# Kernel optimization log

Hardware: AMD Instinct MI355X
Metric: run time of the kernel (lower is better)

## Reference

```python
"""Two-layer interleaved hybrid streaming-encoder trunk.

Layer i uses token mixer (i mod 2):
  mixer 0 = LFM2-style short gated convolution: y = W_out(B * dwconv3(C * V)),
            with [B | C | V] = x @ W_in (one combined input projection).
  mixer 1 = Conformer convolution module: pointwise D->2D + GLU -> causal
            depthwise conv (width 31) -> LayerNorm over channels -> swish ->
            pointwise D->D.
Every layer: x += mixer(RMSNorm(x)); x += SwiGLU(RMSNorm(x)). Final RMSNorm.
All convolutions are causal (left-padded), hence chunk-causal.

Input  x: (BATCH, SEQ, D_MODEL) float32
Output  : (BATCH, SEQ, D_MODEL)
"""
import jax, jax.numpy as jnp
from jax import lax

D_MODEL = 1024
BATCH = 8
SEQ = 4096
DEPTH = 2

N_MIXERS = 2
N_A = (DEPTH + 1) // 2
N_B = DEPTH // 2
SHORT_CONV_WIDTH = 3
CONFORMER_CONV_WIDTH = 31
D_FF = ((8 * D_MODEL // 3 + 255) // 256) * 256
RMS_EPS = 1e-6
LN_EPS = 1e-5


def rms_norm(x, g):
    xf = x.astype(jnp.float32)
    y = xf * lax.rsqrt(jnp.mean(xf * xf, axis=-1, keepdims=True) + RMS_EPS)
    return (y * g.astype(jnp.float32)).astype(x.dtype)


def layer_norm(x, g, b):
    xf = x.astype(jnp.float32)
    mu = jnp.mean(xf, axis=-1, keepdims=True)
    var = jnp.mean(jnp.square(xf - mu), axis=-1, keepdims=True)
    y = (xf - mu) * lax.rsqrt(var + LN_EPS)
    return (y * g.astype(jnp.float32) + b.astype(jnp.float32)).astype(x.dtype)


def causal_depthwise_conv(x, w):
    k = w.shape[0]
    return lax.conv_general_dilated(
        x, w[:, None, :].astype(x.dtype), window_strides=(1,),
        padding=[(k - 1, 0)], dimension_numbers=("NWC", "WIO", "NWC"),
        feature_group_count=x.shape[-1])


def short_gated_conv(h, w_in, w_conv, w_out):
    bcv = jnp.einsum("bsd,de->bse", h, w_in)
    gate_b, gate_c, v = jnp.split(bcv, 3, axis=-1)
    y = gate_b * causal_depthwise_conv(gate_c * v, w_conv)
    return jnp.einsum("bsd,de->bse", y, w_out)


def conformer_conv_module(h, w_pw1, b_pw1, w_dw, b_dw, ln_g, ln_b, w_pw2, b_pw2):
    u = jnp.einsum("bsd,de->bse", h, w_pw1) + b_pw1
    a, g = jnp.split(u, 2, axis=-1)
    u = a * jax.nn.sigmoid(g)
    u = causal_depthwise_conv(u, w_dw) + b_dw
    u = jax.nn.silu(layer_norm(u, ln_g, ln_b))
    return jnp.einsum("bsd,de->bse", u, w_pw2) + b_pw2


def swiglu(h, w_gate, w_up, w_down):
    gu = jax.nn.silu(jnp.einsum("bsd,df->bsf", h, w_gate)) * jnp.einsum("bsd,df->bsf", h, w_up)
    return jnp.einsum("bsf,fd->bsd", gu, w_down)


def setup_inputs(seed: int = 0) -> dict:
    key = jax.random.key(seed)
    ks = jax.random.split(key, 24)
    D, F = D_MODEL, D_FF
    nrm = lambda k, shape, fan_in: jax.random.normal(k, shape, jnp.float32) * (fan_in ** -0.5)
    gain = lambda k, shape: 1.0 + 0.02 * jax.random.normal(k, shape, jnp.float32)
    small = lambda k, shape: 0.02 * jax.random.normal(k, shape, jnp.float32)
    return {
        "x": jax.random.normal(ks[0], (BATCH, SEQ, D), jnp.float32),
        "a_norm": gain(ks[1], (N_A, D)),
        "a_w_in": nrm(ks[2], (N_A, D, 3 * D), D),
        "a_conv": nrm(ks[3], (N_A, SHORT_CONV_WIDTH, D), SHORT_CONV_WIDTH),
        "a_w_out": nrm(ks[4], (N_A, D, D), D),
        "b_norm": gain(ks[5], (N_B, D)),
        "b_w_pw1": nrm(ks[6], (N_B, D, 2 * D), D),
        "b_b_pw1": small(ks[7], (N_B, 2 * D)),
        "b_conv": nrm(ks[8], (N_B, CONFORMER_CONV_WIDTH, D), CONFORMER_CONV_WIDTH),
        "b_b_conv": small(ks[9], (N_B, D)),
        "b_ln_g": gain(ks[10], (N_B, D)),
        "b_ln_b": small(ks[11], (N_B, D)),
        "b_w_pw2": nrm(ks[12], (N_B, D, D), D),
        "b_b_pw2": small(ks[13], (N_B, D)),
        "ffn_norm": gain(ks[14], (DEPTH, D)),
        "ffn_w_gate": nrm(ks[15], (DEPTH, D, F), D),
        "ffn_w_up": nrm(ks[16], (DEPTH, D, F), D),
        "ffn_w_down": nrm(ks[17], (DEPTH, F, D), F),
        "final_norm": gain(ks[18], (D,)),
    }


def reference(x, a_norm, a_w_in, a_conv, a_w_out,
              b_norm, b_w_pw1, b_b_pw1, b_conv, b_b_conv, b_ln_g, b_ln_b, b_w_pw2, b_b_pw2,
              ffn_norm, ffn_w_gate, ffn_w_up, ffn_w_down, final_norm):
    h = x
    for i in range(DEPTH):
        j = i // N_MIXERS
        if i % N_MIXERS == 0:
            h = h + short_gated_conv(rms_norm(h, a_norm[j]), a_w_in[j], a_conv[j], a_w_out[j])
        else:
            h = h + conformer_conv_module(
                rms_norm(h, b_norm[j]), b_w_pw1[j], b_b_pw1[j], b_conv[j], b_b_conv[j],
                b_ln_g[j], b_ln_b[j], b_w_pw2[j], b_b_pw2[j])
        h = h + swiglu(rms_norm(h, ffn_norm[i]), ffn_w_gate[i], ffn_w_up[i], ffn_w_down[i])
    return rms_norm(h, final_norm)
```

## Files before the change

kernel.hip:

```cpp
#include <hip/hip_runtime.h>
#include <hip/hip_cooperative_groups.h>
#include <cstdio>
#include <cstdint>
namespace cg = cooperative_groups;
#ifndef MK_PER_PHASE
#define MK_PER_PHASE 1
#endif
namespace pg8 {
#define PG8_LAS __attribute__((address_space(3)))
typedef unsigned short bf16_t;
typedef short bf16x8 __attribute__((ext_vector_type(8)));
typedef float f32x4 __attribute__((ext_vector_type(4)));
typedef unsigned u32x4 __attribute__((ext_vector_type(4)));
constexpr int BM = 256, BK = 64, HALF = 128, HTB = HALF * BK * 2  , STAGE_BYTES = 8 * HTB, NXCD = 8, WGM = 8;

__host__ __device__ __forceinline__ int lds_byte(int r, int c) { const int st = (r >> 4) * 2 + (c >> 5), rr = r & 15, cc = c & 31, ob = rr * 64 + cc * 2; return st * 1024 + (ob ^ (((ob >> 9) & 1) << 5)); }
__host__ __device__ __forceinline__ void stage_rc(int b, int& R, int& C) { const int st = b / 1024, sb = b % 1024, swz = sb ^ (((sb >> 9) & 1) << 5); R = (st >> 1) * 16 + swz / 64; C = (st & 1) * 32 + (swz % 64) / 2; }
__host__ __device__ __forceinline__ int perm32(int rho) { const int n = rho >> 4, i = rho & 15; return 8 * (i >> 2) + 4 * n + (i & 3); }

struct Unit { int pm, pn; };
struct Gemm { const bf16_t* A; const bf16_t* Bt; int M, N, K; };

struct StaticOrder {
    int nM, nN, nwg, G, c;
    __host__ __device__ void init(int M, int N, int G_, int c_) { nM = M / BM; nN = N / BM; nwg = nM * nN; G = G_; c = c_; }
    __host__ __device__ bool next(int i, Unit& u) const {
        const long L = (long)i * G + c; if (L >= nwg) return false;
        int wgid = (int)L; { const int q = nwg / NXCD, r = nwg % NXCD, xcd = wgid % NXCD, off = wgid / NXCD; wgid = (xcd < r ? xcd * (q + 1) : r * (q + 1) + (xcd - r) * q) + off; }
        const int nig = WGM * nN, gid = wgid / nig, fm = gid * WGM, gsz = (nM - fm) < WGM ? (nM - fm) : WGM;
        u.pm = fm + ((wgid % nig) % gsz); u.pn = (wgid % nig) / gsz; return true;
    }
    __device__ __forceinline__ void a_ready(const Unit&) const {}
    __device__ __forceinline__ void done(const Unit&) const {}
};

__device__ __forceinline__ unsigned cvt_pk_bf16(float lo, float hi) { unsigned r; asm volatile("v_cvt_pk_bf16_f32 %0, %1, %2" : "=v"(r) : "v"(lo), "v"(hi)); return r; }
typedef float f32x2 __attribute__((ext_vector_type(2)));
__device__ __forceinline__ float sigmoid_f(float x) { return __builtin_amdgcn_rcpf(1.0f + __builtin_amdgcn_exp2f(-1.4426950408889634f * x)); }
constexpr int NSTAT = 16;
__device__ __forceinline__ void load_rscale(const float* stats, int row0, int fq, float (&rs)[2][4]) {
#pragma unroll
    for (int ai = 0; ai < 2; ++ai)
#pragma unroll
        for (int m = 0; m < 4; ++m) {
            const f32x4 p = *(const f32x4*)(stats + (size_t)(row0 + ai * HALF + m * 16) * NSTAT + fq * 4);
            float s = (p[0] + p[1]) + (p[2] + p[3]); s += __shfl_xor(s, 16); s += __shfl_xor(s, 32);
            rs[ai][m] = 1.0f / sqrtf(s * (1.0f / 1024.0f) + 1e-6f);
        }
}
__device__ __forceinline__ u32x4 pack8(const f32x4 v0, const f32x4 v1) { u32x4 w; w.x = cvt_pk_bf16(v0[0], v0[1]); w.y = cvt_pk_bf16(v0[2], v0[3]); w.z = cvt_pk_bf16(v1[0], v1[1]); w.w = cvt_pk_bf16(v1[2], v1[3]); return w; }
template <int MODE> struct EpiPair {
    static constexpr bool PERM = true, AFTER_DRAIN = false;
    bf16_t* O; int ldc; bf16_t* O2; const float* stats; const float* bias;
    __device__ __forceinline__ void operator()(const f32x4 (&acc)[2][2][4][2], const Unit& u, int wr, int wc, int fr, int fq) const {
        const int row0 = u.pm * BM + wr * 64 + fr, cw = wc * 32 + 8 * fq;
        float rs[2][4]; load_rscale(stats, row0, fq, rs);
        if (MODE == 2 && u.pn >= 8) {
#pragma unroll
            for (int ai = 0; ai < 2; ++ai)
#pragma unroll
                for (int m = 0; m < 4; ++m) { const float r = rs[ai][m]; bf16_t* rowp = O2 + (size_t)(row0 + ai * HALF + m * 16) * 1024 + (u.pn - 8) * BM + cw;
#pragma unroll
                    for (int bj = 0; bj < 2; ++bj) *(u32x4*)(rowp + bj * HALF) = pack8(acc[ai][bj][m][0] * r, acc[ai][bj][m][1] * r); }
            return;
        }
        f32x4 bp[2], bq[2];
#pragma unroll
        for (int n = 0; n < 2; ++n) { bp[n] = (f32x4){0.f, 0.f, 0.f, 0.f}; bq[n] = bp[n]; if (MODE == 1) { bp[n] = *(const f32x4*)(bias + u.pn * HALF + cw + 4 * n); bq[n] = *(const f32x4*)(bias + 1024 + u.pn * HALF + cw + 4 * n); } }
#pragma unroll
        for (int ai = 0; ai < 2; ++ai)
#pragma unroll
            for (int m = 0; m < 4; ++m) { const float r = rs[ai][m]; bf16_t* rowp = O + (size_t)(row0 + ai * HALF + m * 16) * ldc + u.pn * HALF + cw;
                f32x4 o[2];
#pragma unroll
                for (int n = 0; n < 2; ++n) { const f32x4 p = acc[ai][0][m][n] * r + bp[n], q = acc[ai][1][m][n] * r + bq[n];
#pragma unroll
                    for (int e = 0; e < 4; ++e) {
                        if (MODE == 0) o[n][e] = p[e] * sigmoid_f(p[e]) * q[e];
                        else if (MODE == 1) o[n][e] = p[e] * sigmoid_f(q[e]);
                        else o[n][e] = p[e] * q[e]; } }
                *(u32x4*)rowp = pack8(o[0], o[1]); }
    }
};
struct EpiRes {
    static constexpr bool PERM = true, AFTER_DRAIN = false;
    const float* base; float* out; bf16_t* hb; float* stats; const float* bias;
    __device__ __forceinline__ void operator()(const f32x4 (&acc)[2][2][4][2], const Unit& u, int wr, int wc, int fr, int fq) const {
        const int row0 = u.pm * BM + wr * 64 + fr, col0 = u.pn * BM + wc * 32 + 8 * fq;
        f32x4 bv[2][2];
#pragma unroll
        for (int bj = 0; bj < 2; ++bj)
#pragma unroll
            for (int n = 0; n < 2; ++n) bv[bj][n] = bias ? *(const f32x4*)(bias + col0 + bj * HALF + 4 * n) : (f32x4){0.f, 0.f, 0.f, 0.f};
#pragma unroll
        for (int ai = 0; ai < 2; ++ai)
#pragma unroll
            for (int m = 0; m < 4; ++m) { const int row = row0 + ai * HALF + m * 16; const size_t off = (size_t)row * 1024 + col0; float ss = 0.f;
#pragma unroll
                for (int bj = 0; bj < 2; ++bj) {
                    const f32x4 b0 = *(const f32x4*)(base + off + bj * HALF), b1 = *(const f32x4*)(base + off + bj * HALF + 4);
                    const f32x4 v0 = b0 + acc[ai][bj][m][0] + bv[bj][0], v1 = b1 + acc[ai][bj][m][1] + bv[bj][1];
                    *(f32x4*)(out + off + bj * HALF) = v0; *(f32x4*)(out + off + bj * HALF + 4) = v1;
                    ss += (v0[0] * v0[0] + v0[1] * v0[1]) + (v0[2] * v0[2] + v0[3] * v0[3]) + (v1[0] * v1[0] + v1[1] * v1[1]) + (v1[2] * v1[2] + v1[3] * v1[3]);
                    if (hb) *(u32x4*)(hb + off + bj * HALF) = pack8(v0, v1); }
                if (stats) { ss += __shfl_xor(ss, 16); ss += __shfl_xor(ss, 32); if (fq == 0) stats[(size_t)row * NSTAT + u.pn * 4 + wc] = ss; } }
    }
};
template <class Epi, class Sched, bool ALIGN_EPI = false, bool SP2 = false>
__device__ __forceinline__ void gemm_phase(PG8_LAS unsigned char* lds, const Gemm g, const Sched& S, const Epi& E) {
    const int tid = threadIdx.x, wid = __builtin_amdgcn_readfirstlane(tid >> 6), lane = tid & 63, wr = wid >> 2, wc = wid & 3, fr = lane & 15, fq = lane >> 4;
    const int K = g.K, nt = K / BK;
    unsigned voffA[2], voffB[2];
#pragma unroll
    for (int i = 0; i < 2; ++i) { int R, C; stage_rc(tid * 16 + i * 8192, R, C); const int Rb = Epi::PERM ? ((R & ~31) + perm32(R & 31)) : R;
        voffA[i] = (unsigned)(R * K + C) * 2u; voffB[i] = (unsigned)(Rb * K + C) * 2u; }
    const size_t kstep = (size_t)(BK * 2);
    const size_t hstep = (size_t)HALF * K * 2;
    const size_t tstep = 2 * hstep;
    const unsigned ldsw = (unsigned)wid * 1024u;
    const int aoff = lds_byte(wr * 64 + fr, fq * 8), boff = lds_byte(wc * 32 + fr, fq * 8);
#define PG8_SA(b, h) (((b) * 2 + (h)) * HTB)
#define PG8_SB(b, h) ((4 + (b) * 2 + (h)) * HTB)
#define PG8_STAGE(bufoff, gbase, voff) do { _Pragma("unroll") for (int _i = 0; _i < 2; ++_i) \
        __builtin_amdgcn_global_load_lds((const unsigned*)((const char*)(gbase) + (voff)[_i]), (PG8_LAS unsigned*)(lds + (bufoff) + ldsw + _i * 8192), 16, 0, 0); } while (0)
#define PG8_LDA(dst, b, h) do { _Pragma("unroll") for (int m = 0; m < 4; ++m) _Pragma("unroll") for (int k = 0; k < 2; ++k) dst[m][k] = *(const PG8_LAS bf16x8*)(lds + PG8_SA(b, h) + aoff + m * 2048 + k * 1024); } while (0)
#define PG8_LDB(dst, b, h) do { _Pragma("unroll") for (int n = 0; n < 2; ++n) _Pragma("unroll") for (int k = 0; k < 2; ++k) dst[n][k] = *(const PG8_LAS bf16x8*)(lds + PG8_SB(b, h) + boff + n * 2048 + k * 1024); } while (0)
#define PG8_MMA(ai, bj, At, Bt) do { __builtin_amdgcn_s_setprio(1); _Pragma("unroll") for (int m = 0; m < 4; ++m) _Pragma("unroll") for (int n = 0; n < 2; ++n) _Pragma("unroll") for (int k = 0; k < 2; ++k) \
        acc[ai][bj][m][n] = __builtin_amdgcn_mfma_f32_16x16x32_bf16(Bt[n][k], At[m][k], acc[ai][bj][m][n], 0, 0, 0); __builtin_amdgcn_s_setprio(0); } while (0)
#define PG8_WAIT_V(n) asm volatile("s_waitcnt vmcnt(" #n ")" ::: "memory")
#define PG8_WAIT_L(n) asm volatile("s_waitcnt lgkmcnt(" #n ")" ::: "memory")
#define PG8_BAR __builtin_amdgcn_s_barrier()
#define PG8_SCHED __builtin_amdgcn_sched_barrier(0)
    Unit cur, nxt; int ui = 0;
    if (!S.next(0, cur)) return;
    f32x4 acc[2][2][4][2];
#pragma unroll
    for (int a = 0; a < 2; ++a)
#pragma unroll
        for (int b = 0; b < 2; ++b)
#pragma unroll
            for (int m = 0; m < 4; ++m)
#pragma unroll
                for (int n = 0; n < 2; ++n) acc[a][b][m][n] = (f32x4){0.f, 0.f, 0.f, 0.f};
    bf16x8 At[4][2], B0[2][2], B1[2][2];
    const char* cA = (const char*)g.A + (size_t)cur.pm * tstep; const char* cB = (const char*)g.Bt + (size_t)cur.pn * tstep;
    S.a_ready(cur);
    if constexpr (SP2) {
        PG8_STAGE(PG8_SB(0, 0), cB, voffB); PG8_STAGE(PG8_SB(0, 1), cB + hstep, voffB); PG8_STAGE(PG8_SA(0, 0), cA, voffA); PG8_STAGE(PG8_SA(0, 1), cA + hstep, voffA);
        if (wr == 1) PG8_BAR;
        PG8_WAIT_V(2); PG8_BAR;
        PG8_STAGE(PG8_SB(1, 0), cB + kstep, voffB); PG8_STAGE(PG8_SA(1, 0), cA + kstep, voffA); PG8_STAGE(PG8_SB(1, 1), cB + hstep + kstep, voffB);
        PG8_WAIT_V(6); PG8_BAR;
    } else {
        PG8_STAGE(PG8_SB(0, 0), cB, voffB); PG8_STAGE(PG8_SA(0, 0), cA, voffA); PG8_STAGE(PG8_SB(0, 1), cB + hstep, voffB); PG8_STAGE(PG8_SA(0, 1), cA + hstep, voffA);
        if (wr == 1) PG8_BAR;
        PG8_WAIT_V(4); PG8_BAR;
        PG8_STAGE(PG8_SB(1, 0), cB + kstep, voffB); PG8_STAGE(PG8_SA(1, 0), cA + kstep, voffA); PG8_STAGE(PG8_SB(1, 1), cB + hstep + kstep, voffB);
        PG8_WAIT_V(6); PG8_BAR;
    }
    for (;;) {
        const bool has_next = S.next(ui + 1, nxt);
        const char* nA = has_next ? (const char*)g.A + (size_t)nxt.pm * tstep : cA; const char* nB = has_next ? (const char*)g.Bt + (size_t)nxt.pn * tstep : cB;
        for (int t = 0; t < nt; t += 2) {
            const bool last = (t == nt - 2);
            const char* a1 = cA + (size_t)(t + 1) * kstep;
            const char* a2 = last ? nA : cA + (size_t)(t + 2) * kstep; const char* b2 = last ? nB : cB + (size_t)(t + 2) * kstep;
            const char* a3 = a2 + kstep; const char* b3 = b2 + kstep;
            if (last && has_next) S.a_ready(nxt);
            if constexpr (SP2) {
            PG8_LDB(B0, 0, 0); PG8_LDB(B1, 0, 1); PG8_SCHED; PG8_LDA(At, 0, 0); PG8_STAGE(PG8_SA(1, 1), a1 + hstep, voffA);
            PG8_WAIT_V(8); PG8_WAIT_L(0); PG8_BAR; PG8_MMA(0, 0, At, B0); PG8_MMA(0, 1, At, B1); PG8_BAR; PG8_SCHED;
            PG8_LDA(At, 0, 1); PG8_STAGE(PG8_SB(0, 0), b2, voffB); PG8_STAGE(PG8_SB(0, 1), b2 + hstep, voffB); PG8_STAGE(PG8_SA(0, 0), a2, voffA);
            PG8_WAIT_V(8); PG8_WAIT_L(0); PG8_BAR; PG8_MMA(1, 0, At, B0); PG8_MMA(1, 1, At, B1); PG8_BAR; PG8_SCHED;
            PG8_LDB(B0, 1, 0); PG8_LDB(B1, 1, 1); PG8_SCHED; PG8_LDA(At, 1, 0); PG8_STAGE(PG8_SA(0, 1), a2 + hstep, voffA);
            PG8_WAIT_V(8); PG8_WAIT_L(0); PG8_BAR; PG8_MMA(0, 0, At, B0); PG8_MMA(0, 1, At, B1); PG8_BAR; PG8_SCHED;
            PG8_LDA(At, 1, 1); PG8_STAGE(PG8_SB(1, 0), b3, voffB); PG8_STAGE(PG8_SB(1, 1), b3 + hstep, voffB); PG8_STAGE(PG8_SA(1, 0), a3, voffA);
            PG8_WAIT_V(8); PG8_WAIT_L(0); PG8_BAR; PG8_MMA(1, 0, At, B0); PG8_MMA(1, 1, At, B1); PG8_BAR; PG8_SCHED;
            } else {
            PG8_LDB(B0, 0, 0); PG8_SCHED; PG8_LDA(At, 0, 0); PG8_STAGE(PG8_SA(1, 1), a1 + hstep, voffA);
            PG8_WAIT_L(8); PG8_BAR; PG8_WAIT_L(0); PG8_MMA(0, 0, At, B0); PG8_BAR; PG8_SCHED;
            PG8_LDB(B1, 0, 1); PG8_STAGE(PG8_SB(0, 0), b2, voffB);
            PG8_BAR; PG8_WAIT_L(0); PG8_MMA(0, 1, At, B1); PG8_BAR;
            PG8_LDA(At, 0, 1); PG8_STAGE(PG8_SA(0, 0), a2, voffA);
            PG8_BAR; PG8_WAIT_L(0); PG8_MMA(1, 0, At, B0); PG8_BAR; PG8_SCHED;
            PG8_STAGE(PG8_SB(0, 1), b2 + hstep, voffB);
            PG8_WAIT_V(6); PG8_BAR; PG8_MMA(1, 1, At, B1); PG8_BAR;
            PG8_LDB(B0, 1, 0); PG8_SCHED; PG8_LDA(At, 1, 0); PG8_STAGE(PG8_SA(0, 1), a2 + hstep, voffA);
            PG8_WAIT_L(8); PG8_BAR; PG8_WAIT_L(0); PG8_MMA(0, 0, At, B0); PG8_BAR; PG8_SCHED;
            PG8_LDB(B1, 1, 1); PG8_STAGE(PG8_SB(1, 0), b3, voffB);
            PG8_BAR; PG8_WAIT_L(0); PG8_MMA(0, 1, At, B1); PG8_BAR;
            PG8_LDA(At, 1, 1); PG8_STAGE(PG8_SA(1, 0), a3, voffA);
            PG8_BAR; PG8_WAIT_L(0); PG8_MMA(1, 0, At, B0); PG8_BAR; PG8_SCHED;
            PG8_STAGE(PG8_SB(1, 1), b3 + hstep, voffB);
            PG8_WAIT_V(6); PG8_BAR; PG8_MMA(1, 1, At, B1); PG8_BAR;
            }
        }
        if constexpr (ALIGN_EPI) { if (wr == 0) PG8_BAR; }
        if constexpr (!Epi::AFTER_DRAIN) { E(acc, cur, wr, wc, fr, fq); S.done(cur); }
        if (!has_next) break;
#pragma unroll
        for (int a = 0; a < 2; ++a)
#pragma unroll
            for (int b = 0; b < 2; ++b)
#pragma unroll
                for (int m = 0; m < 4; ++m)
#pragma unroll
                    for (int n = 0; n < 2; ++n) acc[a][b][m][n] = (f32x4){0.f, 0.f, 0.f, 0.f};
        cur = nxt; cA = nA; cB = nB; ++ui;
        if constexpr (ALIGN_EPI) { if (wr == 1) PG8_BAR; }
    }
    PG8_WAIT_V(0);
    if constexpr (!ALIGN_EPI) { if (wr == 0) PG8_BAR; }
    PG8_BAR;
    if constexpr (Epi::AFTER_DRAIN) { E.fused(acc, cur, wr, wc, fr, fq, lds, wid, lane); S.done(cur); }
#undef PG8_SA
#undef PG8_SB
#undef PG8_STAGE
#undef PG8_LDA
#undef PG8_LDB
#undef PG8_MMA
#undef PG8_WAIT_V
#undef PG8_WAIT_L
#undef PG8_BAR
#undef PG8_SCHED
}
}

constexpr int NWAVES = 8, NTHR = NWAVES * 64;
constexpr int BATCH = 8, SEQ = 4096, D = 1024, FF = 2816, M = BATCH * SEQ;
constexpr int KCONF = 31;
constexpr float RMS_EPS = 1e-6f, LN_EPS = 1e-5f;
constexpr int NPHASE = 12;
constexpr size_t MiB = 1u << 20;
constexpr size_t WS_STATS = 1 * MiB;
constexpr size_t WS_WIN = 4 * MiB, WS_WOUT = 10 * MiB, WS_PW1 = 12 * MiB, WS_PW2 = 16 * MiB;
constexpr size_t WS_WGU0 = 18 * MiB, WS_WGU1 = 29 * MiB, WS_WDN0 = 40 * MiB, WS_WDN1 = 46 * MiB;
constexpr size_t WS_XB = 64 * MiB;
constexpr size_t WS_H = 128 * MiB;
constexpr size_t WS_BG = 256 * MiB, WS_CV = 320 * MiB, WS_Y = 384 * MiB;
constexpr size_t WS_GU = 256 * MiB;
constexpr size_t WS_END = 448 * MiB;
static_assert(WS_WDN1 + (size_t)D * FF * 2 <= WS_XB && WS_WGU0 + (size_t)2 * FF * D * 2 <= WS_WGU1 && WS_WDN0 + (size_t)D * FF * 2 <= WS_WDN1 && WS_GU + (size_t)M * FF * 2 <= WS_END, "d_ws map");
constexpr int RING_BYTES = 131072;
constexpr int LDS_BYTES = 147456;

#define GAS __attribute__((address_space(1)))
#define LAS __attribute__((address_space(3)))
typedef unsigned short bf16;
typedef unsigned v4u __attribute__((ext_vector_type(4)));
typedef unsigned v2u __attribute__((ext_vector_type(2)));
typedef float f32x4 __attribute__((ext_vector_type(4)));
typedef float f32x2 __attribute__((ext_vector_type(2)));
#define LDS_WAIT() asm volatile("s_waitcnt lgkmcnt(0)" ::: "memory")
__device__ __forceinline__ unsigned f2bf(float f) { unsigned u = __builtin_bit_cast(unsigned, f); return (u + 0x7fffu + ((u >> 16) & 1u)) >> 16; }
__device__ __forceinline__ unsigned pk2(float lo, float hi) { return f2bf(lo) | (f2bf(hi) << 16); }
__device__ __forceinline__ float bf_lo(unsigned u) { return __builtin_bit_cast(float, u << 16); }
__device__ __forceinline__ float bf_hi(unsigned u) { return __builtin_bit_cast(float, u & 0xffff0000u); }
__device__ __forceinline__ float wave_sum(float v) {
#pragma unroll
    for (int o = 1; o < 64; o <<= 1) v += __shfl_xor(v, o);
    return v;
}
__device__ __forceinline__ float sigm(float x) { return __builtin_amdgcn_rcpf(1.0f + __builtin_amdgcn_exp2f(-1.4426950408889634f * x)); }

__device__ __forceinline__ void p0_transpose_item(const float* W, int K, int N, const float* gain, bf16* WT, int kb, int n0, int drow0, LAS float* scr, int lane) {
    const int k0 = 64 * kb;
#pragma unroll 8
    for (int i = 0; i < 32; ++i) { const int kk = 2 * i + (lane >> 5); scr[kk * 33 + (lane & 31)] = W[(size_t)(k0 + kk) * N + n0 + (lane & 31)]; }
    LDS_WAIT(); asm volatile("" ::: "memory");
    const int c = lane & 7;
    float gk[8];
#pragma unroll
    for (int e = 0; e < 8; ++e) gk[e] = gain ? gain[k0 + 8 * c + e] : 1.0f;
#pragma unroll
    for (int j = 0; j < 4; ++j) { const int n = (lane >> 3) + 8 * j; const LAS float* s = scr + (8 * c) * 33 + n;
        v4u o; o.x = pk2(s[0 * 33] * gk[0], s[1 * 33] * gk[1]); o.y = pk2(s[2 * 33] * gk[2], s[3 * 33] * gk[3]); o.z = pk2(s[4 * 33] * gk[4], s[5 * 33] * gk[5]); o.w = pk2(s[6 * 33] * gk[6], s[7 * 33] * gk[7]);
        *(GAS v4u*)(WT + (size_t)(drow0 + n) * K + k0 + 8 * c) = o; }
    LDS_WAIT(); asm volatile("" ::: "memory");
}
__device__ __forceinline__ int inter128(int j, int h) { return 256 * (j >> 7) + 128 * h + (j & 127); }

struct Args { const float* in[19]; float* out; unsigned char* ws; int ph_lo, ph_hi; };

__global__ void __launch_bounds__(NTHR, 2) trunk_fwd(Args args) {
    extern __shared__ __attribute__((aligned(16))) unsigned char lds_raw[];
    LAS unsigned char* lds = (LAS unsigned char*)lds_raw;
    const int tid = threadIdx.x, lane = tid & 63, wave = __builtin_amdgcn_readfirstlane(tid >> 6);
    const int G = gridDim.x, bid = blockIdx.x;
    unsigned char* ws = args.ws;
    const float* x = args.in[0];
    const float *a_norm = args.in[1], *a_w_in = args.in[2], *a_conv = args.in[3], *a_w_out = args.in[4];
    const float *b_norm = args.in[5], *b_w_pw1 = args.in[6], *b_b_pw1 = args.in[7], *b_conv = args.in[8], *b_b_conv = args.in[9], *b_ln_g = args.in[10], *b_ln_b = args.in[11], *b_w_pw2 = args.in[12], *b_b_pw2 = args.in[13];
    const float *ffn_norm = args.in[14], *ffn_w_gate = args.in[15], *ffn_w_up = args.in[16], *ffn_w_down = args.in[17], *final_norm = args.in[18];
    float* out = args.out;
    float* STATS = (float*)(ws + WS_STATS);
    bf16 *Win_t = (bf16*)(ws + WS_WIN), *Wout_t = (bf16*)(ws + WS_WOUT), *Wpw1_t = (bf16*)(ws + WS_PW1), *Wpw2_t = (bf16*)(ws + WS_PW2);
    bf16 *XB = (bf16*)(ws + WS_XB), *BG = (bf16*)(ws + WS_BG), *CV = (bf16*)(ws + WS_CV), *Y = (bf16*)(ws + WS_Y), *GU = (bf16*)(ws + WS_GU);
    float* H = (float*)(ws + WS_H);
    const int lo = args.ph_lo, hi = args.ph_hi;
#define IN(k) (lo <= (k) && (k) < hi)
#if MK_PER_PHASE
#define SEAM(k) do { } while (0)
#else
#define SEAM(k) do { if (IN(k) && IN((k) + 1)) { __threadfence(); cg::this_grid().sync(); } } while (0)
#endif

    if (IN(0)) {
        LAS float* scr = (LAS float*)(lds + wave * 16384);
        const int gw = bid * NWAVES + wave, NGW = G * NWAVES;
        constexpr int I_IN = 16 * 96, I_SQ = 16 * 32, I_PW1 = 16 * 64, I_GU = 16 * 88, I_DN = 44 * 32;
        constexpr int NITEMS = I_IN + 2 * I_SQ + I_PW1 + 4 * I_GU + 2 * I_DN;
        for (int it = gw; it < NITEMS; it += NGW) {
            int r = it;
            if (r < I_IN) { const int kb = r / 96, n0 = 32 * (r % 96); const int dr = n0 < 1024 ? 2048 + n0 : (n0 < 2048 ? inter128(n0 - 1024, 0) : inter128(n0 - 2048, 1));
                p0_transpose_item(a_w_in, D, 3 * D, a_norm, Win_t, kb, n0, dr, scr, lane); continue; } r -= I_IN;
            if (r < I_SQ) { const int kb = r / 32, n0 = 32 * (r % 32); p0_transpose_item(a_w_out, D, D, nullptr, Wout_t, kb, n0, n0, scr, lane); continue; } r -= I_SQ;
            if (r < I_SQ) { const int kb = r / 32, n0 = 32 * (r % 32); p0_transpose_item(b_w_pw2, D, D, nullptr, Wpw2_t, kb, n0, n0, scr, lane); continue; } r -= I_SQ;
            if (r < I_PW1) { const int kb = r / 64, n0 = 32 * (r % 64); const int dr = n0 < 1024 ? inter128(n0, 0) : inter128(n0 - 1024, 1);
                p0_transpose_item(b_w_pw1, D, 2 * D, b_norm, Wpw1_t, kb, n0, dr, scr, lane); continue; } r -= I_PW1;
            if (r < 4 * I_GU) { const int q = r / I_GU, rr = r % I_GU, layer = q >> 1, hsel = q & 1; const int kb = rr / 88, n0 = 32 * (rr % 88);
                const float* W = (hsel ? ffn_w_up : ffn_w_gate) + (size_t)layer * D * FF; bf16* WT = (bf16*)(ws + (layer ? WS_WGU1 : WS_WGU0));
                p0_transpose_item(W, D, FF, ffn_norm + layer * D, WT, kb, n0, inter128(n0, hsel), scr, lane); continue; } r -= 4 * I_GU;
            { const int layer = r / I_DN, rr = r % I_DN; const int kb = rr / 32, n0 = 32 * (rr % 32);
                p0_transpose_item(ffn_w_down + (size_t)layer * FF * D, FF, D, nullptr, (bf16*)(ws + (layer ? WS_WDN1 : WS_WDN0)), kb, n0, n0, scr, lane); }
        }
        for (int m = gw; m < M; m += NGW) {
            const GAS f32x4* xr = (const GAS f32x4*)(x + (size_t)m * D) + lane; f32x4 v[4]; float s = 0.f;
#pragma unroll
            for (int j = 0; j < 4; ++j) { v[j] = xr[64 * j]; s += (v[j].x * v[j].x + v[j].y * v[j].y) + (v[j].z * v[j].z + v[j].w * v[j].w); }
            s = wave_sum(s);
            GAS v2u* o8 = (GAS v2u*)(XB + (size_t)m * D) + lane;
#pragma unroll
            for (int j = 0; j < 4; ++j) { v2u o; o.x = pk2(v[j].x, v[j].y); o.y = pk2(v[j].z, v[j].w); o8[64 * j] = o; }
            if (lane < pg8::NSTAT) STATS[(size_t)m * pg8::NSTAT + lane] = lane == 0 ? s : 0.f;
        }
    }
    SEAM(0);
    if (IN(1)) {
        pg8::Gemm g{XB, Win_t, M, 3 * D, D}; pg8::StaticOrder S; S.init(M, 3 * D, G, bid);
        pg8::EpiPair<2> E{CV, D, BG, STATS, nullptr};
        pg8::gemm_phase<pg8::EpiPair<2>, pg8::StaticOrder, true, true>(lds, g, S, E);
    }
    SEAM(1);
    if (IN(2)) {
        const int cg8 = tid & 127, sub = tid >> 7;
        float w0[8], w1[8], w2[8];
#pragma unroll
        for (int e = 0; e < 8; ++e) { w0[e] = a_conv[8 * cg8 + e]; w1[e] = a_conv[D + 8 * cg8 + e]; w2[e] = a_conv[2 * D + 8 * cg8 + e]; }
        constexpr int CH = 32;
        for (int chunk = bid * 4 + sub; chunk < M / CH; chunk += G * 4) {
            const int t0 = chunk * CH; const bool first = (t0 & (SEQ - 1)) == 0;
            const GAS v4u* cvp = (const GAS v4u*)(CV + (size_t)t0 * D + 8 * cg8); const GAS v4u* bgp = (const GAS v4u*)(BG + (size_t)t0 * D + 8 * cg8); GAS v4u* yp = (GAS v4u*)(Y + (size_t)t0 * D + 8 * cg8);
            float p2[8], p1[8];
            { v4u a = (v4u){0u, 0u, 0u, 0u}, b = a; if (!first) { a = cvp[-2 * (D / 8)]; b = cvp[-1 * (D / 8)]; }
#pragma unroll
              for (int e = 0; e < 4; ++e) { p2[2 * e] = bf_lo(a[e]); p2[2 * e + 1] = bf_hi(a[e]); p1[2 * e] = bf_lo(b[e]); p1[2 * e + 1] = bf_hi(b[e]); } }
#pragma unroll 8
            for (int t = 0; t < CH; ++t) {
                const v4u c = cvp[t * (D / 8)], bgv = bgp[t * (D / 8)]; float cur[8], o[8];
#pragma unroll
                for (int e = 0; e < 4; ++e) { cur[2 * e] = bf_lo(c[e]); cur[2 * e + 1] = bf_hi(c[e]); }
#pragma unroll
                for (int e = 0; e < 4; ++e) { o[2 * e] = bf_lo(bgv[e]) * (w0[2 * e] * p2[2 * e] + w1[2 * e] * p1[2 * e] + w2[2 * e] * cur[2 * e]);
                                              o[2 * e + 1] = bf_hi(bgv[e]) * (w0[2 * e + 1] * p2[2 * e + 1] + w1[2 * e + 1] * p1[2 * e + 1] + w2[2 * e + 1] * cur[2 * e + 1]); }
                v4u ov; ov.x = pk2(o[0], o[1]); ov.y = pk2(o[2], o[3]); ov.z = pk2(o[4], o[5]); ov.w = pk2(o[6], o[7]);
                yp[t * (D / 8)] = ov;
#pragma unroll
                for (int e = 0; e < 8; ++e) { p2[e] = p1[e]; p1[e] = cur[e]; }
            }
        }
    }
    SEAM(2);
    if (IN(3)) {
        pg8::Gemm g{Y, Wout_t, M, D, D}; pg8::StaticOrder S; S.init(M, D, G, bid);
        pg8::EpiRes E{x, H, XB, STATS, nullptr};
        pg8::gemm_phase<pg8::EpiRes, pg8::StaticOrder, true, true>(lds, g, S, E);
    }
    SEAM(3);
    if (IN(4)) {
        pg8::Gemm g{XB, (const bf16*)(ws + WS_WGU0), M, 2 * FF, D}; pg8::StaticOrder S; S.init(M, 2 * FF, G, bid);
        pg8::EpiPair<0> E{GU, FF, nullptr, STATS, nullptr};
        pg8::gemm_phase<pg8::EpiPair<0>, pg8::StaticOrder, true, true>(lds, g, S, E);
    }
    SEAM(4);
    if (IN(5)) {
        pg8::Gemm g{GU, (const bf16*)(ws + WS_WDN0), M, D, FF}; pg8::StaticOrder S; S.init(M, D, G, bid);
        pg8::EpiRes E{H, H, XB, STATS, nullptr};
        pg8::gemm_phase<pg8::EpiRes, pg8::StaticOrder, true, true>(lds, g, S, E);
    }
    SEAM(5);
    if (IN(6)) {
        pg8::Gemm g{XB, Wpw1_t, M, 2 * D, D}; pg8::StaticOrder S; S.init(M, 2 * D, G, bid);
        pg8::EpiPair<1> E{BG, D, nullptr, STATS, b_b_pw1};
        pg8::gemm_phase<pg8::EpiPair<1>, pg8::StaticOrder, true, true>(lds, g, S, E);
    }
    SEAM(6);
    if (IN(7)) {
        const int c0 = 2 * tid;
        f32x2 w[KCONF];
#pragma unroll
        for (int k = 0; k < KCONF; ++k) w[k] = *(const f32x2*)(b_conv + k * D + c0);
        const f32x2 cb = *(const f32x2*)(b_b_conv + c0);
        LAS float* T = (LAS float*)lds;
        for (int tile = bid; tile < M / 32; tile += G) {
            const int t0 = tile * 32; const bool first = (t0 & (SEQ - 1)) == 0;
            f32x2 acc[32];
#pragma unroll
            for (int t = 0; t < 32; ++t) acc[t] = cb;
            const GAS unsigned* src = (const GAS unsigned*)(BG + ((long)t0 - 30) * D + c0);
#pragma unroll
            for (int s = 0; s < 62; ++s) {
                unsigned u = 0u; if (!(s < 30 && first)) u = src[(long)s * (D / 2)];
                const f32x2 xv = (f32x2){bf_lo(u), bf_hi(u)};
#pragma unroll
                for (int t = (s > 30 ? s - 30 : 0); t <= (s < 31 ? s : 31); ++t) acc[t] += w[s - t] * xv;
            }
#pragma unroll
            for (int t = 0; t < 32; ++t) *(LAS f32x2*)(T + t * D + c0) = acc[t];
            __syncthreads();
#pragma unroll
            for (int q = 0; q < 4; ++q) { const int t = wave * 4 + q; f32x4 v[4]; float s = 0.f;
#pragma unroll
                for (int j = 0; j < 4; ++j) { v[j] = *(const LAS f32x4*)(T + t * D + 4 * lane + 256 * j); s += (v[j].x + v[j].y) + (v[j].z + v[j].w); }
                const float mean = wave_sum(s) * (1.f / D); float s2 = 0.f;
#pragma unroll
                for (int j = 0; j < 4; ++j) { v[j] = v[j] - mean; s2 += (v[j].x * v[j].x + v[j].y * v[j].y) + (v[j].z * v[j].z + v[j].w * v[j].w); }
                const float rstd = 1.f / sqrtf(wave_sum(s2) * (1.f / D) + LN_EPS);
                GAS v2u* o8 = (GAS v2u*)(CV + (size_t)(t0 + t) * D) + lane;
#pragma unroll
                for (int j = 0; j < 4; ++j) { const f32x4 gg = *(const f32x4*)(b_ln_g + 4 * lane + 256 * j), bb = *(const f32x4*)(b_ln_b + 4 * lane + 256 * j);
                    f32x4 y = v[j] * rstd * gg + bb; y.x *= sigm(y.x); y.y *= sigm(y.y); y.z *= sigm(y.z); y.w *= sigm(y.w);
                    v2u o; o.x = pk2(y.x, y.y); o.y = pk2(y.z, y.w); o8[64 * j] = o; } }
            __syncthreads();
        }
    }
    SEAM(7);
    if (IN(8)) {
        pg8::Gemm g{CV, Wpw2_t, M, D, D}; pg8::StaticOrder S; S.init(M, D, G, bid);
        pg8::EpiRes E{H, H, XB, STATS, b_b_pw2};
        pg8::gemm_phase<pg8::EpiRes, pg8::StaticOrder, true, true>(lds, g, S, E);
    }
    SEAM(8);
    if (IN(9)) {
        pg8::Gemm g{XB, (const bf16*)(ws + WS_WGU1), M, 2 * FF, D}; pg8::StaticOrder S; S.init(M, 2 * FF, G, bid);
        pg8::EpiPair<0> E{GU, FF, nullptr, STATS, nullptr};
        pg8::gemm_phase<pg8::EpiPair<0>, pg8::StaticOrder, true, true>(lds, g, S, E);
    }
    SEAM(9);
    if (IN(10)) {
        pg8::Gemm g{GU, (const bf16*)(ws + WS_WDN1), M, D, FF}; pg8::StaticOrder S; S.init(M, D, G, bid);
        pg8::EpiRes E{H, out, nullptr, nullptr, nullptr};
        pg8::gemm_phase<pg8::EpiRes, pg8::StaticOrder, true, true>(lds, g, S, E);
    }
    SEAM(10);
    if (IN(11)) {
        const int gw = bid * NWAVES + wave, NGW = G * NWAVES;
        f32x4 gn[4];
#pragma unroll
        for (int j = 0; j < 4; ++j) gn[j] = *(const f32x4*)(final_norm + 4 * lane + 256 * j);
        for (int m = gw; m < M; m += NGW) {
            GAS f32x4* xr = (GAS f32x4*)(out + (size_t)m * D) + lane; f32x4 v[4]; float s = 0.f;
#pragma unroll
            for (int j = 0; j < 4; ++j) { v[j] = xr[64 * j]; s += (v[j].x * v[j].x + v[j].y * v[j].y) + (v[j].z * v[j].z + v[j].w * v[j].w); }
            const float r = 1.f / sqrtf(wave_sum(s) * (1.f / D) + RMS_EPS);
#pragma unroll
            for (int j = 0; j < 4; ++j) xr[64 * j] = v[j] * r * gn[j];
        }
    }
#undef IN
#undef SEAM
}

extern "C" void kernel_launch(void* const* d_in, const int* in_sizes, int n_in, void* d_out, int out_size, void* d_ws, size_t ws_size, hipStream_t stream) {
    static int grid = 0;
    if (grid == 0) {
        if (n_in != 19 || in_sizes[0] != M * D || out_size != M * D || ws_size < WS_END) { fprintf(stderr, "kernel_launch: shape/workspace mismatch: n_in %d in0 %d out %d ws %zu (need %zu); nothing launched\n", n_in, n_in > 0 ? in_sizes[0] : -1, out_size, ws_size, (size_t)WS_END); grid = -1; return; }
        int dev = 0, cus = 0, per_cu = 0;
        if (hipGetDevice(&dev) != hipSuccess || hipDeviceGetAttribute(&cus, hipDeviceAttributeMultiprocessorCount, dev) != hipSuccess) { fprintf(stderr, "kernel_launch: device query failed\n"); grid = -1; return; }
        if (hipFuncSetAttribute((const void*)trunk_fwd, hipFuncAttributeMaxDynamicSharedMemorySize, LDS_BYTES) != hipSuccess) { fprintf(stderr, "kernel_launch: hipFuncSetAttribute failed\n"); grid = -1; return; }
        if (hipOccupancyMaxActiveBlocksPerMultiprocessor(&per_cu, (const void*)trunk_fwd, NTHR, LDS_BYTES) != hipSuccess || per_cu < 1) { fprintf(stderr, "kernel_launch: occupancy query says %d blocks/CU; using 1\n", per_cu); per_cu = 1; }
        (void)hipGetLastError();
        grid = cus * per_cu;
    }
    if (grid < 0) return;
    Args a{};
    for (int i = 0; i < 19; ++i) a.in[i] = (const float*)d_in[i];
    a.out = (float*)d_out; a.ws = (unsigned char*)d_ws;
#if MK_PER_PHASE
    for (int p = 0; p < NPHASE; ++p) { a.ph_lo = p; a.ph_hi = p + 1; hipLaunchKernelGGL(trunk_fwd, dim3(grid), dim3(NTHR), LDS_BYTES, stream, a); }
#else
    a.ph_lo = 0; a.ph_hi = NPHASE;
    void* kargs[] = {&a};
    hipError_t e = hipLaunchCooperativeKernel((const void*)trunk_fwd, dim3(grid), dim3(NTHR), kargs, LDS_BYTES, stream);
    if (e != hipSuccess) fprintf(stderr, "kernel_launch: cooperative launch failed: %s (grid %d)\n", hipGetErrorString(e), grid);
#endif
}
```

Before: 1.764 ms.

## Switch to one cooperative launch with XCD-hierarchical barriers and bf16 residual stream

Replaces the per-phase kernel launches with a single cooperative persistent launch. Phases are separated by a custom two-level XCD-local/global atomic barrier, with the barrier words zeroed by a memset before launch. The fp32 residual buffer H is dropped: the residual is kept only in bf16 (XB), and per-row RMS statistics are reduced through LDS to one value per N-tile and staged into LDS for the following GEMM epilogue. It also reworks the conformer depthwise-conv/LayerNorm phase into a register-sliding, double-buffered pipeline, and adds DPP wave reductions, nontemporal loads and stores, and a smaller WGM grouping. Together these aim to cut launch gaps, global residual traffic and epilogue cost, at the price of extra bf16 rounding of the residual and riskier spin-barrier synchronisation.

```diff
diff --git a/kernel.hip b/kernel.hip
--- a/kernel.hip
+++ b/kernel.hip
@@ -3,8 +3,11 @@
 #include <cstdio>
 #include <cstdint>
 namespace cg = cooperative_groups;
+#ifndef MK_PROBE_PHASE
+#define MK_PROBE_PHASE -1
+#endif
 #ifndef MK_PER_PHASE
-#define MK_PER_PHASE 1
+#define MK_PER_PHASE 0
 #endif
 namespace pg8 {
 #define PG8_LAS __attribute__((address_space(3)))
@@ -12,7 +15,7 @@
 typedef short bf16x8 __attribute__((ext_vector_type(8)));
 typedef float f32x4 __attribute__((ext_vector_type(4)));
 typedef unsigned u32x4 __attribute__((ext_vector_type(4)));
-constexpr int BM = 256, BK = 64, HALF = 128, HTB = HALF * BK * 2  , STAGE_BYTES = 8 * HTB, NXCD = 8, WGM = 8;
+constexpr int BM = 256, BK = 64, HALF = 128, HTB = HALF * BK * 2  , STAGE_BYTES = 8 * HTB, NXCD = 8, WGM = 4;
 
 __host__ __device__ __forceinline__ int lds_byte(int r, int c) { const int st = (r >> 4) * 2 + (c >> 5), rr = r & 15, cc = c & 31, ob = rr * 64 + cc * 2; return st * 1024 + (ob ^ (((ob >> 9) & 1) << 5)); }
 __host__ __device__ __forceinline__ void stage_rc(int b, int& R, int& C) { const int st = b / 1024, sb = b % 1024, swz = sb ^ (((sb >> 9) & 1) << 5); R = (st >> 1) * 16 + swz / 64; C = (st & 1) * 32 + (swz % 64) / 2; }
@@ -37,7 +40,7 @@
 __device__ __forceinline__ unsigned cvt_pk_bf16(float lo, float hi) { unsigned r; asm volatile("v_cvt_pk_bf16_f32 %0, %1, %2" : "=v"(r) : "v"(lo), "v"(hi)); return r; }
 typedef float f32x2 __attribute__((ext_vector_type(2)));
 __device__ __forceinline__ float sigmoid_f(float x) { return __builtin_amdgcn_rcpf(1.0f + __builtin_amdgcn_exp2f(-1.4426950408889634f * x)); }
-constexpr int NSTAT = 16;
+constexpr int NSTAT = 4;
 __device__ __forceinline__ void load_rscale(const float* stats, int row0, int fq, float (&rs)[2][4]) {
 #pragma unroll
     for (int ai = 0; ai < 2; ++ai)
@@ -51,17 +54,21 @@
 __device__ __forceinline__ u32x4 pack8(const f32x4 v0, const f32x4 v1) { u32x4 w; w.x = cvt_pk_bf16(v0[0], v0[1]); w.y = cvt_pk_bf16(v0[2], v0[3]); w.z = cvt_pk_bf16(v1[0], v1[1]); w.w = cvt_pk_bf16(v1[2], v1[3]); return w; }
 template <int MODE> struct EpiPair {
     static constexpr bool PERM = true, AFTER_DRAIN = false;
-    bf16_t* O; int ldc; bf16_t* O2; const float* stats; const float* bias;
-    __device__ __forceinline__ void operator()(const f32x4 (&acc)[2][2][4][2], const Unit& u, int wr, int wc, int fr, int fq) const {
+    bf16_t* O; int ldc; bf16_t* O2; const PG8_LAS float* rsl; const float* bias;
+    __device__ __forceinline__ void operator()(const f32x4 (&acc)[2][2][4][2], const Unit& u, int ui, int wr, int wc, int fr, int fq) const {
         const int row0 = u.pm * BM + wr * 64 + fr, cw = wc * 32 + 8 * fq;
-        float rs[2][4]; load_rscale(stats, row0, fq, rs);
+        float rs[2][4];
+#pragma unroll
+        for (int ai = 0; ai < 2; ++ai)
+#pragma unroll
+            for (int m = 0; m < 4; ++m) rs[ai][m] = rsl[ui * BM + ai * HALF + wr * 64 + m * 16 + fr];
         if (MODE == 2 && u.pn >= 8) {
 #pragma unroll
             for (int ai = 0; ai < 2; ++ai)
 #pragma unroll
                 for (int m = 0; m < 4; ++m) { const float r = rs[ai][m]; bf16_t* rowp = O2 + (size_t)(row0 + ai * HALF + m * 16) * 1024 + (u.pn - 8) * BM + cw;
 #pragma unroll
-                    for (int bj = 0; bj < 2; ++bj) *(u32x4*)(rowp + bj * HALF) = pack8(acc[ai][bj][m][0] * r, acc[ai][bj][m][1] * r); }
+                    for (int bj = 0; bj < 2; ++bj) __builtin_nontemporal_store(pack8(acc[ai][bj][m][0] * r, acc[ai][bj][m][1] * r), (u32x4*)(rowp + bj * HALF)); }
             return;
         }
         f32x4 bp[2], bq[2];
@@ -70,40 +77,49 @@
 #pragma unroll
         for (int ai = 0; ai < 2; ++ai)
 #pragma unroll
-            for (int m = 0; m < 4; ++m) { const float r = rs[ai][m]; bf16_t* rowp = O + (size_t)(row0 + ai * HALF + m * 16) * ldc + u.pn * HALF + cw;
+            for (int m = 0; m < 4; ++m) { const float r = rs[ai][m], r2 = r * r, rc = -1.4426950408889634f * r; bf16_t* rowp = O + (size_t)(row0 + ai * HALF + m * 16) * ldc + u.pn * HALF + cw;
                 f32x4 o[2];
 #pragma unroll
-                for (int n = 0; n < 2; ++n) { const f32x4 p = acc[ai][0][m][n] * r + bp[n], q = acc[ai][1][m][n] * r + bq[n];
-#pragma unroll
-                    for (int e = 0; e < 4; ++e) {
-                        if (MODE == 0) o[n][e] = p[e] * sigmoid_f(p[e]) * q[e];
-                        else if (MODE == 1) o[n][e] = p[e] * sigmoid_f(q[e]);
-                        else o[n][e] = p[e] * q[e]; } }
-                *(u32x4*)rowp = pack8(o[0], o[1]); }
+                for (int n = 0; n < 2; ++n) { const f32x4 ap = acc[ai][0][m][n], aq = acc[ai][1][m][n];
+                    if (MODE == 0) { const f32x4 t = ap * rc; f32x4 d; d[0] = __builtin_amdgcn_exp2f(t[0]); d[1] = __builtin_amdgcn_exp2f(t[1]); d[2] = __builtin_amdgcn_exp2f(t[2]); d[3] = __builtin_amdgcn_exp2f(t[3]);
+                        d = d + 1.0f; f32x4 s; s[0] = __builtin_amdgcn_rcpf(d[0]); s[1] = __builtin_amdgcn_rcpf(d[1]); s[2] = __builtin_amdgcn_rcpf(d[2]); s[3] = __builtin_amdgcn_rcpf(d[3]);
+                        o[n] = (ap * aq) * (s * r2); }
+                    else if (MODE == 1) { const f32x4 p = ap * r + bp[n], q = aq * r + bq[n], t = q * (-1.4426950408889634f); f32x4 d; d[0] = __builtin_amdgcn_exp2f(t[0]); d[1] = __builtin_amdgcn_exp2f(t[1]); d[2] = __builtin_amdgcn_exp2f(t[2]); d[3] = __builtin_amdgcn_exp2f(t[3]);
+                        d = d + 1.0f; f32x4 s; s[0] = __builtin_amdgcn_rcpf(d[0]); s[1] = __builtin_amdgcn_rcpf(d[1]); s[2] = __builtin_amdgcn_rcpf(d[2]); s[3] = __builtin_amdgcn_rcpf(d[3]);
+                        o[n] = p * s; }
+                    else o[n] = (ap * aq) * r2; }
+                __builtin_nontemporal_store(pack8(o[0], o[1]), (u32x4*)rowp); }
     }
 };
 struct EpiRes {
     static constexpr bool PERM = true, AFTER_DRAIN = false;
-    const float* base; float* out; bf16_t* hb; float* stats; const float* bias;
-    __device__ __forceinline__ void operator()(const f32x4 (&acc)[2][2][4][2], const Unit& u, int wr, int wc, int fr, int fq) const {
+    bf16_t* xb; float* stats; const float* bias; PG8_LAS float* xl;
+    __device__ __forceinline__ void operator()(const f32x4 (&acc)[2][2][4][2], const Unit& u, int ui, int wr, int wc, int fr, int fq) const {
         const int row0 = u.pm * BM + wr * 64 + fr, col0 = u.pn * BM + wc * 32 + 8 * fq;
-        f32x4 bv[2][2];
-#pragma unroll
-        for (int bj = 0; bj < 2; ++bj)
-#pragma unroll
-            for (int n = 0; n < 2; ++n) bv[bj][n] = bias ? *(const f32x4*)(bias + col0 + bj * HALF + 4 * n) : (f32x4){0.f, 0.f, 0.f, 0.f};
-#pragma unroll
-        for (int ai = 0; ai < 2; ++ai)
-#pragma unroll
-            for (int m = 0; m < 4; ++m) { const int row = row0 + ai * HALF + m * 16; const size_t off = (size_t)row * 1024 + col0; float ss = 0.f;
-#pragma unroll
-                for (int bj = 0; bj < 2; ++bj) {
-                    const f32x4 b0 = *(const f32x4*)(base + off + bj * HALF), b1 = *(const f32x4*)(base + off + bj * HALF + 4);
-                    const f32x4 v0 = b0 + acc[ai][bj][m][0] + bv[bj][0], v1 = b1 + acc[ai][bj][m][1] + bv[bj][1];
-                    *(f32x4*)(out + off + bj * HALF) = v0; *(f32x4*)(out + off + bj * HALF + 4) = v1;
+        u32x4 b[2][2][2];
+#define RES_LOAD(g) do { _Pragma("unroll") for (int mm = 0; mm < 2; ++mm) _Pragma("unroll") for (int bj = 0; bj < 2; ++bj) \
+            b[(g) & 1][mm][bj] = *(const u32x4*)(xb + (size_t)(row0 + ((g) >> 1) * HALF + (2 * ((g) & 1) + mm) * 16) * 1024 + col0 + bj * HALF); } while (0)
+        RES_LOAD(0); RES_LOAD(1);
+        asm volatile("" ::: "memory");
+#pragma unroll
+        for (int g = 0; g < 4; ++g) {
+#pragma unroll
+            for (int mm = 0; mm < 2; ++mm) { const int ai = g >> 1, m = 2 * (g & 1) + mm; const int row = row0 + ai * HALF + m * 16; bf16_t* p = xb + (size_t)row * 1024 + col0; float ss = 0.f;
+#pragma unroll
+                for (int bj = 0; bj < 2; ++bj) { const u32x4 bb = b[g & 1][mm][bj];
+                    const f32x4 b0 = (f32x4){__builtin_bit_cast(float, bb.x << 16), __builtin_bit_cast(float, bb.x & 0xffff0000u), __builtin_bit_cast(float, bb.y << 16), __builtin_bit_cast(float, bb.y & 0xffff0000u)};
+                    const f32x4 b1 = (f32x4){__builtin_bit_cast(float, bb.z << 16), __builtin_bit_cast(float, bb.z & 0xffff0000u), __builtin_bit_cast(float, bb.w << 16), __builtin_bit_cast(float, bb.w & 0xffff0000u)};
+                    f32x4 v0 = b0 + acc[ai][bj][m][0], v1 = b1 + acc[ai][bj][m][1];
+                    if (bias) { v0 += *(const f32x4*)(bias + col0 + bj * HALF); v1 += *(const f32x4*)(bias + col0 + bj * HALF + 4); }
                     ss += (v0[0] * v0[0] + v0[1] * v0[1]) + (v0[2] * v0[2] + v0[3] * v0[3]) + (v1[0] * v1[0] + v1[1] * v1[1]) + (v1[2] * v1[2] + v1[3] * v1[3]);
-                    if (hb) *(u32x4*)(hb + off + bj * HALF) = pack8(v0, v1); }
-                if (stats) { ss += __shfl_xor(ss, 16); ss += __shfl_xor(ss, 32); if (fq == 0) stats[(size_t)row * NSTAT + u.pn * 4 + wc] = ss; } }
+                    *(u32x4*)(p + bj * HALF) = pack8(v0, v1); }
+                ss += __shfl_xor(ss, 16); ss += __shfl_xor(ss, 32); if (fq == 0) xl[wc * BM + ai * HALF + wr * 64 + m * 16 + fr] = ss; }
+            asm volatile("" ::: "memory");
+            if (g + 2 < 4) { RES_LOAD(g + 2); asm volatile("" ::: "memory"); }
+        }
+#undef RES_LOAD
+        asm volatile("s_waitcnt lgkmcnt(0)" ::: "memory"); __builtin_amdgcn_s_barrier(); asm volatile("" ::: "memory");
+        if (threadIdx.x < 256) { const int r = threadIdx.x; stats[(size_t)(u.pm * BM + r) * NSTAT + u.pn] = (xl[r] + xl[BM + r]) + (xl[2 * BM + r] + xl[3 * BM + r]); }
     }
 };
 template <class Epi, class Sched, bool ALIGN_EPI = false, bool SP2 = false>
@@ -196,7 +212,7 @@
             }
         }
         if constexpr (ALIGN_EPI) { if (wr == 0) PG8_BAR; }
-        if constexpr (!Epi::AFTER_DRAIN) { E(acc, cur, wr, wc, fr, fq); S.done(cur); }
+        if constexpr (!Epi::AFTER_DRAIN) { E(acc, cur, ui, wr, wc, fr, fq); S.done(cur); }
         if (!has_next) break;
 #pragma unroll
         for (int a = 0; a < 2; ++a)
@@ -236,12 +252,12 @@
 constexpr size_t WS_WIN = 4 * MiB, WS_WOUT = 10 * MiB, WS_PW1 = 12 * MiB, WS_PW2 = 16 * MiB;
 constexpr size_t WS_WGU0 = 18 * MiB, WS_WGU1 = 29 * MiB, WS_WDN0 = 40 * MiB, WS_WDN1 = 46 * MiB;
 constexpr size_t WS_XB = 64 * MiB;
-constexpr size_t WS_H = 128 * MiB;
-constexpr size_t WS_BG = 256 * MiB, WS_CV = 320 * MiB, WS_Y = 384 * MiB;
-constexpr size_t WS_GU = 256 * MiB;
-constexpr size_t WS_END = 448 * MiB;
+constexpr size_t WS_BG = 128 * MiB, WS_CV = 192 * MiB, WS_Y = 256 * MiB;
+constexpr size_t WS_GU = 320 * MiB;
+constexpr size_t WS_END = 496 * MiB;
 static_assert(WS_WDN1 + (size_t)D * FF * 2 <= WS_XB && WS_WGU0 + (size_t)2 * FF * D * 2 <= WS_WGU1 && WS_WDN0 + (size_t)D * FF * 2 <= WS_WDN1 && WS_GU + (size_t)M * FF * 2 <= WS_END, "d_ws map");
 constexpr int RING_BYTES = 131072;
+constexpr int RSL_OFF = RING_BYTES + 4096;
 constexpr int LDS_BYTES = 147456;
 
 #define GAS __attribute__((address_space(1)))
@@ -253,20 +269,93 @@
 typedef float f32x2 __attribute__((ext_vector_type(2)));
 #define LDS_WAIT() asm volatile("s_waitcnt lgkmcnt(0)" ::: "memory")
 __device__ __forceinline__ unsigned f2bf(float f) { unsigned u = __builtin_bit_cast(unsigned, f); return (u + 0x7fffu + ((u >> 16) & 1u)) >> 16; }
-__device__ __forceinline__ unsigned pk2(float lo, float hi) { return f2bf(lo) | (f2bf(hi) << 16); }
+__device__ __forceinline__ unsigned pk2(float lo, float hi) { return pg8::cvt_pk_bf16(lo, hi); }
 __device__ __forceinline__ float bf_lo(unsigned u) { return __builtin_bit_cast(float, u << 16); }
 __device__ __forceinline__ float bf_hi(unsigned u) { return __builtin_bit_cast(float, u & 0xffff0000u); }
+template <int CTRL> __device__ __forceinline__ float dpp_mov(float v) { return __builtin_bit_cast(float, __builtin_amdgcn_update_dpp(0, __builtin_bit_cast(int, v), CTRL, 0xF, 0xF, false)); }
 __device__ __forceinline__ float wave_sum(float v) {
-#pragma unroll
-    for (int o = 1; o < 64; o <<= 1) v += __shfl_xor(v, o);
-    return v;
+    v += dpp_mov<0xB1>(v); v += dpp_mov<0x4E>(v); v += dpp_mov<0x124>(v); v += dpp_mov<0x128>(v);
+    const int iv = __builtin_bit_cast(int, v);
+    const float a = __builtin_bit_cast(float, __builtin_amdgcn_readlane(iv, 0)), b = __builtin_bit_cast(float, __builtin_amdgcn_readlane(iv, 16));
+    const float c = __builtin_bit_cast(float, __builtin_amdgcn_readlane(iv, 32)), d = __builtin_bit_cast(float, __builtin_amdgcn_readlane(iv, 48));
+    return (a + b) + (c + d);
 }
 __device__ __forceinline__ float sigm(float x) { return __builtin_amdgcn_rcpf(1.0f + __builtin_amdgcn_exp2f(-1.4426950408889634f * x)); }
+
+#define XB_TMO      128
+#define XB_XCNT(j)  (256  + 64 * (j))
+#define XB_XSUB(j)  (1280 + 64 * (j))
+#define XB_XGEN(j)  (2304 + 64 * (j))
+#define XB_TOP      3328
+#define XB_TOPGEN   3392
+#define XCD_BAR_WORDS 3456
+#define XB_SPIN_CAP (1u << 18)
+
+__device__ __forceinline__ unsigned xb_ld(unsigned* p)              { return __hip_atomic_load(p, __ATOMIC_RELAXED, __HIP_MEMORY_SCOPE_AGENT); }
+__device__ __forceinline__ unsigned xb_add(unsigned* p, unsigned v) { return __hip_atomic_fetch_add(p, v, __ATOMIC_RELAXED, __HIP_MEMORY_SCOPE_AGENT); }
+__device__ __forceinline__ unsigned xb_xcc_id() { return (unsigned)__builtin_amdgcn_s_getreg((3 << 11) | 20) & 0xFu; }
+#define XB_SPIN(cond, bar) do { unsigned _sp = 0; while (cond) { __builtin_amdgcn_s_sleep(1); \
+    if ((++_sp & 255u) == 0u) { if (xb_ld(&(bar)[XB_TMO])) break; if (_sp > XB_SPIN_CAP) { atomicAdd(&(bar)[XB_TMO], 1u); break; } } } } while (0)
+
+struct XcdBarrier {
+    unsigned* bar; unsigned x;
+    volatile LAS unsigned* st;
+};
+
+__device__ __forceinline__ XcdBarrier xcd_barrier_post(unsigned* bar, volatile LAS unsigned* st) {
+    XcdBarrier b; b.bar = bar; b.x = xb_xcc_id(); b.st = st;
+    if (threadIdx.x == 0) (void)xb_add(&bar[XB_XCNT(b.x)], 1u);
+    return b;
+}
+__device__ __forceinline__ void xcd_barrier_complete(unsigned* bar, unsigned x, unsigned& nloc, unsigned& nx) {
+    const unsigned G = gridDim.x * gridDim.y * gridDim.z;
+    unsigned sum, cnt, mine, sp = 0u;
+    for (;;) {
+        sum = 0u; cnt = 0u; mine = 0u;
+#pragma unroll
+        for (unsigned j = 0; j < 16; ++j) { const unsigned c = xb_ld(&bar[XB_XCNT(j)]); sum += c; cnt += (c > 0u) ? 1u : 0u; mine = (j == x) ? c : mine; }
+        if (sum == G) break;
+        __builtin_amdgcn_s_sleep(1);
+        if ((++sp & 255u) == 0u) { if (xb_ld(&bar[XB_TMO])) break; if (sp > XB_SPIN_CAP) { atomicAdd(&bar[XB_TMO], 1u); break; } }
+    }
+    nloc = mine > 0u ? mine : 1u; nx = cnt > 0u ? cnt : 1u;
+}
+
+__device__ __forceinline__ void xcd_barrier(const XcdBarrier& b, bool local) {
+    asm volatile("s_waitcnt vmcnt(0)" ::: "memory");
+    __syncthreads();
+    if (threadIdx.x == 0) {
+        unsigned* bar = b.bar;
+        __builtin_amdgcn_s_waitcnt(0);
+        unsigned nloc = b.st[0], nx = b.st[1];
+        if (nloc == 0u) { xcd_barrier_complete(bar, b.x, nloc, nx); b.st[0] = nloc; b.st[1] = nx; }
+        const unsigned old = xb_add(&bar[XB_XSUB(b.x)], 1u);
+        const unsigned gen = old / nloc;
+        if (old + 1u == (gen + 1u) * nloc) {
+          if (!local) {
+            __builtin_amdgcn_fence(__ATOMIC_RELEASE, "agent");
+            asm volatile("s_waitcnt vmcnt(0)" ::: "memory");
+            const unsigned og = xb_add(&bar[XB_TOP], 1u);
+            const unsigned tg = og / nx;
+            if (og + 1u == (tg + 1u) * nx) xb_add(&bar[XB_TOPGEN], 1u);
+            else XB_SPIN(xb_ld(&bar[XB_TOPGEN]) == tg, bar);
+          }
+            __builtin_amdgcn_fence(__ATOMIC_ACQUIRE, "agent");
+            xb_add(&bar[XB_XGEN(b.x)], 1u);
+            asm volatile("s_waitcnt vmcnt(0)" ::: "memory");
+        } else {
+            XB_SPIN(xb_ld(&bar[XB_XGEN(b.x)]) == gen, bar);
+            __builtin_amdgcn_fence(__ATOMIC_ACQUIRE, "agent");
+            asm volatile("s_waitcnt vmcnt(0)" ::: "memory");
+        }
+    }
+    __syncthreads();
+}
 
 __device__ __forceinline__ void p0_transpose_item(const float* W, int K, int N, const float* gain, bf16* WT, int kb, int n0, int drow0, LAS float* scr, int lane) {
     const int k0 = 64 * kb;
 #pragma unroll 8
-    for (int i = 0; i < 32; ++i) { const int kk = 2 * i + (lane >> 5); scr[kk * 33 + (lane & 31)] = W[(size_t)(k0 + kk) * N + n0 + (lane & 31)]; }
+    for (int i = 0; i < 32; ++i) { const int kk = 2 * i + (lane >> 5); scr[kk * 33 + (lane & 31)] = __builtin_nontemporal_load(W + (size_t)(k0 + kk) * N + n0 + (lane & 31)); }
     LDS_WAIT(); asm volatile("" ::: "memory");
     const int c = lane & 7;
     float gk[8];
@@ -275,11 +364,16 @@
 #pragma unroll
     for (int j = 0; j < 4; ++j) { const int n = (lane >> 3) + 8 * j; const LAS float* s = scr + (8 * c) * 33 + n;
         v4u o; o.x = pk2(s[0 * 33] * gk[0], s[1 * 33] * gk[1]); o.y = pk2(s[2 * 33] * gk[2], s[3 * 33] * gk[3]); o.z = pk2(s[4 * 33] * gk[4], s[5 * 33] * gk[5]); o.w = pk2(s[6 * 33] * gk[6], s[7 * 33] * gk[7]);
-        *(GAS v4u*)(WT + (size_t)(drow0 + n) * K + k0 + 8 * c) = o; }
+        __builtin_nontemporal_store(o, (GAS v4u*)(WT + (size_t)(drow0 + n) * K + k0 + 8 * c)); }
     LDS_WAIT(); asm volatile("" ::: "memory");
 }
 __device__ __forceinline__ int inter128(int j, int h) { return 256 * (j >> 7) + 128 * h + (j & 127); }
 
+#define FILL_RSL(S) do { LAS float* rsl_ = (LAS float*)(lds + RSL_OFF); f32x4 t_[6]; \
+        _Pragma("unroll") for (int j_ = 0; j_ < 6; ++j_) { pg8::Unit u_; t_[j_] = (f32x4){1.f, 1.f, 1.f, 1.f};        \
+            if (S.next((tid >> 8) + 2 * j_, u_)) t_[j_] = *(const f32x4*)(STATS + (size_t)(u_.pm * 256 + (tid & 255)) * pg8::NSTAT); } \
+        _Pragma("unroll") for (int j_ = 0; j_ < 6; ++j_) rsl_[((tid >> 8) + 2 * j_) * 256 + (tid & 255)] = 1.0f / sqrtf(((t_[j_][0] + t_[j_][1]) + (t_[j_][2] + t_[j_][3])) * (1.0f / D) + RMS_EPS); \
+        __syncthreads(); } while (0)
 struct Args { const float* in[19]; float* out; unsigned char* ws; int ph_lo, ph_hi; };
 
 __global__ void __launch_bounds__(NTHR, 2) trunk_fwd(Args args) {
@@ -296,13 +390,29 @@
     float* STATS = (float*)(ws + WS_STATS);
     bf16 *Win_t = (bf16*)(ws + WS_WIN), *Wout_t = (bf16*)(ws + WS_WOUT), *Wpw1_t = (bf16*)(ws + WS_PW1), *Wpw2_t = (bf16*)(ws + WS_PW2);
     bf16 *XB = (bf16*)(ws + WS_XB), *BG = (bf16*)(ws + WS_BG), *CV = (bf16*)(ws + WS_CV), *Y = (bf16*)(ws + WS_Y), *GU = (bf16*)(ws + WS_GU);
-    float* H = (float*)(ws + WS_H);
     const int lo = args.ph_lo, hi = args.ph_hi;
+#if !MK_PER_PHASE
+    volatile LAS unsigned* bst = (volatile LAS unsigned*)(lds + RING_BYTES);
+    if (tid < 4) bst[tid] = 0u;
+    __syncthreads();
+    XcdBarrier bar; bar.bar = (unsigned*)ws; bar.x = xb_xcc_id(); bar.st = bst;
+    if (tid == 0) bst[2] = xb_add(&bar.bar[XB_XCNT(bar.x)], 1u);
+    if (lo < 0) cg::this_grid().sync();
+#endif
 #define IN(k) (lo <= (k) && (k) < hi)
+#if MK_PER_PHASE
+#define XLOCAL() false
+#define VBLK() bid
+#define CVID() bid
+#else
+#define XLOCAL() ((__builtin_amdgcn_readfirstlane(bst[3]) >> 16) != 0)
+#define VBLK() ((int)((__builtin_amdgcn_readfirstlane(bst[3]) >> 16) ? (__builtin_amdgcn_readfirstlane(bst[3]) & 0xffffu) : (unsigned)bid))
+#define CVID() ((int)((__builtin_amdgcn_readfirstlane(bst[3]) >> 16) ? ((__builtin_amdgcn_readfirstlane(bst[3]) & 31u) * 8u + ((__builtin_amdgcn_readfirstlane(bst[3]) & 0xffffu) >> 5)) : (unsigned)bid))
+#endif
 #if MK_PER_PHASE
 #define SEAM(k) do { } while (0)
 #else
-#define SEAM(k) do { if (IN(k) && IN((k) + 1)) { __threadfence(); cg::this_grid().sync(); } } while (0)
+#define SEAM(k) do { if (IN(k) && IN((k) + 1)) { xcd_barrier(bar, XLOCAL()); } } while (0)
 #endif
 
     if (IN(0)) {
@@ -327,18 +437,27 @@
         for (int m = gw; m < M; m += NGW) {
             const GAS f32x4* xr = (const GAS f32x4*)(x + (size_t)m * D) + lane; f32x4 v[4]; float s = 0.f;
 #pragma unroll
-            for (int j = 0; j < 4; ++j) { v[j] = xr[64 * j]; s += (v[j].x * v[j].x + v[j].y * v[j].y) + (v[j].z * v[j].z + v[j].w * v[j].w); }
+            for (int j = 0; j < 4; ++j) { v[j] = __builtin_nontemporal_load(xr + 64 * j); s += (v[j].x * v[j].x + v[j].y * v[j].y) + (v[j].z * v[j].z + v[j].w * v[j].w); }
             s = wave_sum(s);
             GAS v2u* o8 = (GAS v2u*)(XB + (size_t)m * D) + lane;
 #pragma unroll
-            for (int j = 0; j < 4; ++j) { v2u o; o.x = pk2(v[j].x, v[j].y); o.y = pk2(v[j].z, v[j].w); o8[64 * j] = o; }
-            if (lane < pg8::NSTAT) STATS[(size_t)m * pg8::NSTAT + lane] = lane == 0 ? s : 0.f;
+            for (int j = 0; j < 4; ++j) { v2u o; o.x = pk2(v[j].x, v[j].y); o.y = pk2(v[j].z, v[j].w); __builtin_nontemporal_store(o, o8 + 64 * j); }
+            if (lane == 0) *(GAS f32x4*)(STATS + (size_t)m * pg8::NSTAT) = (f32x4){s, 0.f, 0.f, 0.f};
         }
     }
     SEAM(0);
+#if !MK_PER_PHASE
+    if (IN(0) && IN(1)) {
+        if (tid == 0) { unsigned ok = (G == 256) ? 1u : 0u, npop = 0u, xi = 0u;
+            for (unsigned j = 0; j < 16; ++j) { const unsigned c = xb_ld(&bar.bar[XB_XCNT(j)]); if (c) { ok &= (c == 32u) ? 1u : 0u; ++npop; if (j < bar.x) ++xi; } }
+            ok &= (npop == 8u) ? 1u : 0u;
+            bst[3] = ok ? (0x10000u | (xi * 32u + bst[2])) : 0u; }
+        __syncthreads();
+    }
+#endif
     if (IN(1)) {
-        pg8::Gemm g{XB, Win_t, M, 3 * D, D}; pg8::StaticOrder S; S.init(M, 3 * D, G, bid);
-        pg8::EpiPair<2> E{CV, D, BG, STATS, nullptr};
+        pg8::Gemm g{XB, Win_t, M, 3 * D, D}; pg8::StaticOrder S; S.init(M, 3 * D, G, CVID());
+        FILL_RSL(S); pg8::EpiPair<2> E{CV, D, BG, (const LAS float*)(lds + RSL_OFF), nullptr};
         pg8::gemm_phase<pg8::EpiPair<2>, pg8::StaticOrder, true, true>(lds, g, S, E);
     }
     SEAM(1);
@@ -348,7 +467,7 @@
 #pragma unroll
         for (int e = 0; e < 8; ++e) { w0[e] = a_conv[8 * cg8 + e]; w1[e] = a_conv[D + 8 * cg8 + e]; w2[e] = a_conv[2 * D + 8 * cg8 + e]; }
         constexpr int CH = 32;
-        for (int chunk = bid * 4 + sub; chunk < M / CH; chunk += G * 4) {
+        for (int chunk = VBLK() * 4 + sub; chunk < M / CH; chunk += G * 4) {
             const int t0 = chunk * CH; const bool first = (t0 & (SEQ - 1)) == 0;
             const GAS v4u* cvp = (const GAS v4u*)(CV + (size_t)t0 * D + 8 * cg8); const GAS v4u* bgp = (const GAS v4u*)(BG + (size_t)t0 * D + 8 * cg8); GAS v4u* yp = (GAS v4u*)(Y + (size_t)t0 * D + 8 * cg8);
             float p2[8], p1[8];
@@ -357,14 +476,14 @@
               for (int e = 0; e < 4; ++e) { p2[2 * e] = bf_lo(a[e]); p2[2 * e + 1] = bf_hi(a[e]); p1[2 * e] = bf_lo(b[e]); p1[2 * e + 1] = bf_hi(b[e]); } }
 #pragma unroll 8
             for (int t = 0; t < CH; ++t) {
-                const v4u c = cvp[t * (D / 8)], bgv = bgp[t * (D / 8)]; float cur[8], o[8];
+                const v4u c = __builtin_nontemporal_load(cvp + t * (D / 8)), bgv = __builtin_nontemporal_load(bgp + t * (D / 8)); float cur[8], o[8];
 #pragma unroll
                 for (int e = 0; e < 4; ++e) { cur[2 * e] = bf_lo(c[e]); cur[2 * e + 1] = bf_hi(c[e]); }
 #pragma unroll
                 for (int e = 0; e < 4; ++e) { o[2 * e] = bf_lo(bgv[e]) * (w0[2 * e] * p2[2 * e] + w1[2 * e] * p1[2 * e] + w2[2 * e] * cur[2 * e]);
                                               o[2 * e + 1] = bf_hi(bgv[e]) * (w0[2 * e + 1] * p2[2 * e + 1] + w1[2 * e + 1] * p1[2 * e + 1] + w2[2 * e + 1] * cur[2 * e + 1]); }
                 v4u ov; ov.x = pk2(o[0], o[1]); ov.y = pk2(o[2], o[3]); ov.z = pk2(o[4], o[5]); ov.w = pk2(o[6], o[7]);
-                yp[t * (D / 8)] = ov;
+                __builtin_nontemporal_store(ov, yp + t * (D / 8));
 #pragma unroll
                 for (int e = 0; e < 8; ++e) { p2[e] = p1[e]; p1[e] = cur[e]; }
             }
@@ -372,26 +491,26 @@
     }
     SEAM(2);
     if (IN(3)) {
-        pg8::Gemm g{Y, Wout_t, M, D, D}; pg8::StaticOrder S; S.init(M, D, G, bid);
-        pg8::EpiRes E{x, H, XB, STATS, nullptr};
+        pg8::Gemm g{Y, Wout_t, M, D, D}; pg8::StaticOrder S; S.init(M, D, G, CVID());
+        pg8::EpiRes E{XB, STATS, nullptr, (LAS float*)(lds + RSL_OFF)};
         pg8::gemm_phase<pg8::EpiRes, pg8::StaticOrder, true, true>(lds, g, S, E);
     }
     SEAM(3);
     if (IN(4)) {
-        pg8::Gemm g{XB, (const bf16*)(ws + WS_WGU0), M, 2 * FF, D}; pg8::StaticOrder S; S.init(M, 2 * FF, G, bid);
-        pg8::EpiPair<0> E{GU, FF, nullptr, STATS, nullptr};
+        pg8::Gemm g{XB, (const bf16*)(ws + WS_WGU0), M, 2 * FF, D}; pg8::StaticOrder S; S.init(M, 2 * FF, G, CVID());
+        FILL_RSL(S); pg8::EpiPair<0> E{GU, FF, nullptr, (const LAS float*)(lds + RSL_OFF), nullptr};
         pg8::gemm_phase<pg8::EpiPair<0>, pg8::StaticOrder, true, true>(lds, g, S, E);
     }
     SEAM(4);
     if (IN(5)) {
-        pg8::Gemm g{GU, (const bf16*)(ws + WS_WDN0), M, D, FF}; pg8::StaticOrder S; S.init(M, D, G, bid);
-        pg8::EpiRes E{H, H, XB, STATS, nullptr};
+        pg8::Gemm g{GU, (const bf16*)(ws + WS_WDN0), M, D, FF}; pg8::StaticOrder S; S.init(M, D, G, CVID());
+        pg8::EpiRes E{XB, STATS, nullptr, (LAS float*)(lds + RSL_OFF)};
         pg8::gemm_phase<pg8::EpiRes, pg8::StaticOrder, true, true>(lds, g, S, E);
     }
     SEAM(5);
     if (IN(6)) {
-        pg8::Gemm g{XB, Wpw1_t, M, 2 * D, D}; pg8::StaticOrder S; S.init(M, 2 * D, G, bid);
-        pg8::EpiPair<1> E{BG, D, nullptr, STATS, b_b_pw1};
+        pg8::Gemm g{XB, Wpw1_t, M, 2 * D, D}; pg8::StaticOrder S; S.init(M, 2 * D, G, CVID());
+        FILL_RSL(S); pg8::EpiPair<1> E{BG, D, nullptr, (const LAS float*)(lds + RSL_OFF), b_b_pw1};
         pg8::gemm_phase<pg8::EpiPair<1>, pg8::StaticOrder, true, true>(lds, g, S, E);
     }
     SEAM(6);
@@ -401,55 +520,67 @@
 #pragma unroll
         for (int k = 0; k < KCONF; ++k) w[k] = *(const f32x2*)(b_conv + k * D + c0);
         const f32x2 cb = *(const f32x2*)(b_b_conv + c0);
-        LAS float* T = (LAS float*)lds;
-        for (int tile = bid; tile < M / 32; tile += G) {
-            const int t0 = tile * 32; const bool first = (t0 & (SEQ - 1)) == 0;
-            f32x2 acc[32];
-#pragma unroll
-            for (int t = 0; t < 32; ++t) acc[t] = cb;
-            const GAS unsigned* src = (const GAS unsigned*)(BG + ((long)t0 - 30) * D + c0);
-#pragma unroll
-            for (int s = 0; s < 62; ++s) {
-                unsigned u = 0u; if (!(s < 30 && first)) u = src[(long)s * (D / 2)];
-                const f32x2 xv = (f32x2){bf_lo(u), bf_hi(u)};
-#pragma unroll
-                for (int t = (s > 30 ? s - 30 : 0); t <= (s < 31 ? s : 31); ++t) acc[t] += w[s - t] * xv;
-            }
-#pragma unroll
-            for (int t = 0; t < 32; ++t) *(LAS f32x2*)(T + t * D + c0) = acc[t];
+        f32x4 lng4[4], lnb4[4];
+#pragma unroll
+        for (int j = 0; j < 4; ++j) { lng4[j] = *(const f32x4*)(b_ln_g + 4 * lane + 256 * j); lnb4[j] = *(const f32x4*)(b_ln_b + 4 * lane + 256 * j); }
+        constexpr int TT = 16, NTILE = M / TT; const int per = (NTILE + G - 1) / G, tb = VBLK() * per, te = (tb + per < NTILE) ? tb + per : NTILE, nt_ = te - tb;
+        unsigned xr[30 + TT];
+        if (nt_ > 0) { const int t0 = tb * TT; const bool first = (t0 & (SEQ - 1)) == 0; const GAS unsigned* src = (const GAS unsigned*)(BG + (size_t)t0 * D + c0);
+#pragma unroll
+            for (int s = 0; s < 30 + TT; ++s) { const bool pad = first && s < 30; const unsigned u = src[(long)(pad ? 0 : s - 30) * (D / 2)]; xr[s] = pad ? 0u : u; } }
+#define P7_CONV(i_) do { f32x2 acc[TT]; \
+            _Pragma("unroll") for (int t = 0; t < TT; ++t) acc[t] = cb; \
+            _Pragma("unroll") for (int s = 0; s < 30 + TT; ++s) { const f32x2 xv = (f32x2){bf_lo(xr[s]), bf_hi(xr[s])}; \
+                _Pragma("unroll") for (int t = (s > 30 ? s - 30 : 0); t <= (s < TT ? s : TT - 1); ++t) acc[t] += w[s - t] * xv; } \
+            LAS float* Tw = (LAS float*)(lds + ((i_) & 1) * 65536); \
+            _Pragma("unroll") for (int t = 0; t < TT; ++t) *(LAS f32x2*)(Tw + t * D + c0) = acc[t]; } while (0)
+#define P7_LN(i_) do { const LAS float* Tr = (const LAS float*)(lds + ((i_) & 1) * 65536); const int tbase = (tb + (i_)) * TT; \
+            _Pragma("unroll") for (int q = 0; q < 2; ++q) { const int t = wave * 2 + q; f32x4 v[4]; float s = 0.f, s2 = 0.f; \
+                _Pragma("unroll") for (int j = 0; j < 4; ++j) { v[j] = *(const LAS f32x4*)(Tr + t * D + 4 * lane + 256 * j); s += (v[j].x + v[j].y) + (v[j].z + v[j].w); s2 += (v[j].x * v[j].x + v[j].y * v[j].y) + (v[j].z * v[j].z + v[j].w * v[j].w); } \
+                const float mean = wave_sum(s) * (1.f / D); const float var = fmaxf(wave_sum(s2) * (1.f / D) - mean * mean, 0.f); \
+                const float rstd = 1.f / sqrtf(var + LN_EPS); \
+                GAS v2u* o8 = (GAS v2u*)(CV + (size_t)(tbase + t) * D) + lane; \
+                _Pragma("unroll") for (int j = 0; j < 4; ++j) { const f32x4 gg = lng4[j], bb = lnb4[j]; \
+                    f32x4 y = (v[j] - mean) * rstd * gg + bb; y.x *= sigm(y.x); y.y *= sigm(y.y); y.z *= sigm(y.z); y.w *= sigm(y.w); \
+                    v2u o; o.x = pk2(y.x, y.y); o.y = pk2(y.z, y.w); __builtin_nontemporal_store(o, o8 + 64 * j); } } } while (0)
+        for (int i = 0; i <= nt_; ++i) {
+            unsigned xn[TT];
+            if (i + 1 < nt_) { const GAS unsigned* src = (const GAS unsigned*)(BG + (size_t)((tb + i + 1) * TT) * D + c0);
+#pragma unroll
+                for (int s = 0; s < TT; ++s) xn[s] = __builtin_nontemporal_load(src + (long)s * (D / 2)); }
+            else {
+#pragma unroll
+                for (int s = 0; s < TT; ++s) xn[s] = 0u; }
+            if (i == 0) { P7_CONV(i); }
+            else if (i == nt_) { P7_LN(i - 1); }
+            else if (wave < 4) { P7_CONV(i); P7_LN(i - 1); }
+            else { P7_LN(i - 1); P7_CONV(i); }
             __syncthreads();
-#pragma unroll
-            for (int q = 0; q < 4; ++q) { const int t = wave * 4 + q; f32x4 v[4]; float s = 0.f;
-#pragma unroll
-                for (int j = 0; j < 4; ++j) { v[j] = *(const LAS f32x4*)(T + t * D + 4 * lane + 256 * j); s += (v[j].x + v[j].y) + (v[j].z + v[j].w); }
-                const float mean = wave_sum(s) * (1.f / D); float s2 = 0.f;
-#pragma unroll
-                for (int j = 0; j < 4; ++j) { v[j] = v[j] - mean; s2 += (v[j].x * v[j].x + v[j].y * v[j].y) + (v[j].z * v[j].z + v[j].w * v[j].w); }
-                const float rstd = 1.f / sqrtf(wave_sum(s2) * (1.f / D) + LN_EPS);
-                GAS v2u* o8 = (GAS v2u*)(CV + (size_t)(t0 + t) * D) + lane;
-#pragma unroll
-                for (int j = 0; j < 4; ++j) { const f32x4 gg = *(const f32x4*)(b_ln_g + 4 * lane + 256 * j), bb = *(const f32x4*)(b_ln_b + 4 * lane + 256 * j);
-                    f32x4 y = v[j] * rstd * gg + bb; y.x *= sigm(y.x); y.y *= sigm(y.y); y.z *= sigm(y.z); y.w *= sigm(y.w);
-                    v2u o; o.x = pk2(y.x, y.y); o.y = pk2(y.z, y.w); o8[64 * j] = o; } }
-            __syncthreads();
-        }
+            const bool nfirst = (((tb + i + 1) * TT) & (SEQ - 1)) == 0;
+#pragma unroll
+            for (int s = 0; s < 30; ++s) xr[s] = nfirst ? 0u : xr[s + TT];
+#pragma unroll
+            for (int s = 0; s < TT; ++s) xr[30 + s] = xn[s];
+        }
+#undef P7_CONV
+#undef P7_LN
     }
     SEAM(7);
     if (IN(8)) {
-        pg8::Gemm g{CV, Wpw2_t, M, D, D}; pg8::StaticOrder S; S.init(M, D, G, bid);
-        pg8::EpiRes E{H, H, XB, STATS, b_b_pw2};
+        pg8::Gemm g{CV, Wpw2_t, M, D, D}; pg8::StaticOrder S; S.init(M, D, G, CVID());
+        pg8::EpiRes E{XB, STATS, b_b_pw2, (LAS float*)(lds + RSL_OFF)};
         pg8::gemm_phase<pg8::EpiRes, pg8::StaticOrder, true, true>(lds, g, S, E);
     }
     SEAM(8);
     if (IN(9)) {
-        pg8::Gemm g{XB, (const bf16*)(ws + WS_WGU1), M, 2 * FF, D}; pg8::StaticOrder S; S.init(M, 2 * FF, G, bid);
-        pg8::EpiPair<0> E{GU, FF, nullptr, STATS, nullptr};
+        pg8::Gemm g{XB, (const bf16*)(ws + WS_WGU1), M, 2 * FF, D}; pg8::StaticOrder S; S.init(M, 2 * FF, G, CVID());
+        FILL_RSL(S); pg8::EpiPair<0> E{GU, FF, nullptr, (const LAS float*)(lds + RSL_OFF), nullptr};
         pg8::gemm_phase<pg8::EpiPair<0>, pg8::StaticOrder, true, true>(lds, g, S, E);
     }
     SEAM(9);
     if (IN(10)) {
-        pg8::Gemm g{GU, (const bf16*)(ws + WS_WDN1), M, D, FF}; pg8::StaticOrder S; S.init(M, D, G, bid);
-        pg8::EpiRes E{H, out, nullptr, nullptr, nullptr};
+        pg8::Gemm g{GU, (const bf16*)(ws + WS_WDN1), M, D, FF}; pg8::StaticOrder S; S.init(M, D, G, CVID());
+        pg8::EpiRes E{XB, STATS, nullptr, (LAS float*)(lds + RSL_OFF)};
         pg8::gemm_phase<pg8::EpiRes, pg8::StaticOrder, true, true>(lds, g, S, E);
     }
     SEAM(10);
@@ -458,13 +589,17 @@
         f32x4 gn[4];
 #pragma unroll
         for (int j = 0; j < 4; ++j) gn[j] = *(const f32x4*)(final_norm + 4 * lane + 256 * j);
-        for (int m = gw; m < M; m += NGW) {
-            GAS f32x4* xr = (GAS f32x4*)(out + (size_t)m * D) + lane; f32x4 v[4]; float s = 0.f;
-#pragma unroll
-            for (int j = 0; j < 4; ++j) { v[j] = xr[64 * j]; s += (v[j].x * v[j].x + v[j].y * v[j].y) + (v[j].z * v[j].z + v[j].w * v[j].w); }
-            const float r = 1.f / sqrtf(wave_sum(s) * (1.f / D) + RMS_EPS);
-#pragma unroll
-            for (int j = 0; j < 4; ++j) xr[64 * j] = v[j] * r * gn[j];
+        const int vblk11 = VBLK();
+        for (int mi = 0; mi < (M / 128 + G - 1) / G * 16; ++mi) { const int blk_ = vblk11 + (mi >> 4) * G; if (blk_ >= M / 128) break; const int m = blk_ * 128 + wave * 16 + (mi & 15);
+            const GAS v2u* hr = (const GAS v2u*)(XB + (size_t)m * D) + lane; v2u hv[4];
+#pragma unroll
+            for (int j = 0; j < 4; ++j) hv[j] = __builtin_nontemporal_load(hr + 64 * j);
+            float s = lane < pg8::NSTAT ? STATS[(size_t)m * pg8::NSTAT + lane] : 0.f;
+            s += __shfl_xor(s, 1); s += __shfl_xor(s, 2);
+            const float r = 1.f / sqrtf(__shfl(s, 0) * (1.f / D) + RMS_EPS);
+            GAS f32x4* orow = (GAS f32x4*)(out + (size_t)m * D) + lane;
+#pragma unroll
+            for (int j = 0; j < 4; ++j) { const f32x4 v = (f32x4){bf_lo(hv[j].x), bf_hi(hv[j].x), bf_lo(hv[j].y), bf_hi(hv[j].y)}; __builtin_nontemporal_store(v * r * gn[j], orow + 64 * j); }
         }
     }
 #undef IN
@@ -490,8 +625,12 @@
     for (int p = 0; p < NPHASE; ++p) { a.ph_lo = p; a.ph_hi = p + 1; hipLaunchKernelGGL(trunk_fwd, dim3(grid), dim3(NTHR), LDS_BYTES, stream, a); }
 #else
     a.ph_lo = 0; a.ph_hi = NPHASE;
+    if (hipMemsetAsync(d_ws, 0, 16384, stream) != hipSuccess) { fprintf(stderr, "kernel_launch: memset of the barrier words failed\n"); return; }
     void* kargs[] = {&a};
     hipError_t e = hipLaunchCooperativeKernel((const void*)trunk_fwd, dim3(grid), dim3(NTHR), kargs, LDS_BYTES, stream);
     if (e != hipSuccess) fprintf(stderr, "kernel_launch: cooperative launch failed: %s (grid %d)\n", hipGetErrorString(e), grid);
-#endif
-}
+#if MK_PROBE_PHASE >= 0
+    a.ph_lo = MK_PROBE_PHASE; a.ph_hi = MK_PROBE_PHASE + 1; hipLaunchKernelGGL(trunk_fwd, dim3(grid), dim3(NTHR), LDS_BYTES, stream, a);
+#endif
+#endif
+}
```

After: 1.506 ms. 1.17x faster.
